# Kernel optimization log

Measured on AMD Instinct MI355X. Metric: run time of the kernel, lower is better.

Reference implementation:

```python
"""Hybrid bidirectional encoder trunk (DEPTH layers) applied to two request batches with shared weights.

Each layer: pre-RMSNorm -> ONE combined input projection whose columns are partitioned into
[q | k | v | ssm-input | attention-gate | ssm-gate]. Branch A is a bidirectional S5-style MIMO
complex-diagonal state-space layer (32 groups of 16 channels, 64-dim complex state per group,
ZOH discretisation, associative scan forward and backward, sum of the two directions, + D*u, then
GELU and a GLU that projects to D_MODEL). Branch B is bidirectional grouped-query attention (16 q /
4 kv heads, head_dim 64) with per-head RMS-normalised q/k and 2-D axial rotary positions over the
token grid (row = t // GRID_W, col = t % GRID_W), swept in 128-query blocks, then projected to
D_MODEL. Branches are merged by per-channel sigmoid gates computed from the normalised input, then
one output projection adds to the residual. Then pre-RMSNorm squared-ReLU MLP (4*D_MODEL).

Inputs:  x_prompt (BATCH, SEQ, D_MODEL), x_sample (DEC_BATCH, DEC_SEQ, D_MODEL), weights stacked
         with a leading DEPTH axis.
Outputs: (y_prompt (BATCH, SEQ, D_MODEL), y_sample (DEC_BATCH, DEC_SEQ, D_MODEL)).
"""
import math
import jax, jax.numpy as jnp
from jax import lax

D_MODEL = 1024
BATCH = 16
SEQ = 4096
DEPTH = 2
DEC_BATCH = 2
DEC_SEQ = 8192

GRID_W = 64
N_Q_HEADS = 16
N_KV_HEADS = 4
HEAD_DIM = 64
Q_BLOCK = 128
ROPE_THETA = 10000.0
AXIS_DIM = HEAD_DIM // 2
Q_WIDTH = N_Q_HEADS * HEAD_DIM
KV_WIDTH = N_KV_HEADS * HEAD_DIM
SSM_WIDTH = 512
SSM_GROUP = 16
N_SSM_GROUPS = SSM_WIDTH // SSM_GROUP
SSM_STATE = 64
N_DIRECTIONS = 2
STEP_MIN = 1e-3
STEP_MAX = 1e-1
D_FF = 4 * D_MODEL
EPS = 1e-6
IN_WIDTH = Q_WIDTH + 2 * KV_WIDTH + SSM_WIDTH + 2 * D_MODEL
SPLIT_POINTS = (
    Q_WIDTH,
    Q_WIDTH + KV_WIDTH,
    Q_WIDTH + 2 * KV_WIDTH,
    Q_WIDTH + 2 * KV_WIDTH + SSM_WIDTH,
    Q_WIDTH + 2 * KV_WIDTH + SSM_WIDTH + D_MODEL,
)


def rms_norm(x, gain):
    xf = x.astype(jnp.float32)
    xf = xf * lax.rsqrt(jnp.mean(xf * xf, axis=-1, keepdims=True) + EPS)
    return (xf * gain.astype(jnp.float32)).astype(x.dtype)


def axial_rope_tables(seq_len):
    """cos/sin of shape (L, HEAD_DIM//2): first AXIS_DIM//2 pairs use the row index,
    the remaining pairs use the column index."""
    rows = seq_len // GRID_W
    row_idx = jnp.broadcast_to(jnp.arange(rows)[:, None], (rows, GRID_W)).reshape(seq_len)
    col_idx = jnp.broadcast_to(jnp.arange(GRID_W)[None, :], (rows, GRID_W)).reshape(seq_len)
    inv_freq = ROPE_THETA ** (-jnp.arange(0, AXIS_DIM, 2, dtype=jnp.float32) / AXIS_DIM)
    ang_r = row_idx.astype(jnp.float32)[:, None] * inv_freq[None, :]
    ang_c = col_idx.astype(jnp.float32)[:, None] * inv_freq[None, :]
    ang = jnp.concatenate([ang_r, ang_c], axis=-1)
    return jnp.cos(ang), jnp.sin(ang)


def apply_axial_rope(x, cos, sin):
    xf = x.astype(jnp.float32).reshape(*x.shape[:-1], HEAD_DIM // 2, 2)
    x1, x2 = xf[..., 0], xf[..., 1]
    c = cos[:, None, :]
    s = sin[:, None, :]
    out = jnp.stack([x1 * c - x2 * s, x1 * s + x2 * c], axis=-1).reshape(x.shape)
    return out.astype(x.dtype)


def gqa_attention(q, k, v):
    """Bidirectional GQA swept over 128-query blocks.
    q (B, L, Hq, Dh), k/v (B, L, Hkv, Dh) -> (B, L, Hq*Dh)."""
    b, l = q.shape[0], q.shape[1]
    rep = N_Q_HEADS // N_KV_HEADS
    n_blocks = l // Q_BLOCK
    qb = q.reshape(b, n_blocks, Q_BLOCK, N_KV_HEADS, rep, HEAD_DIM).transpose(1, 0, 2, 3, 4, 5)
    scale = HEAD_DIM ** -0.5

    def block(q_blk):
        s = jnp.einsum("bqgrd,bkgd->bgrqk", q_blk, k,
                       preferred_element_type=jnp.float32) * scale
        p = jax.nn.softmax(s, axis=-1)
        return jnp.einsum("bgrqk,bkgd->bqgrd", p.astype(v.dtype), v)

    o = lax.map(block, qb)
    return o.transpose(1, 0, 2, 3, 4, 5).reshape(b, l, Q_WIDTH)


def _linear_recurrence(e1, e2):
    a1, x1 = e1
    a2, x2 = e2
    return a1 * a2, a2 * x1 + x2


def s5_bidirectional(u, lam_re, lam_im, log_step, b_re, b_im, c_re, c_im, d_skip):
    """u (B, L, SSM_WIDTH); direction-stacked params: lam (2, G, P), log_step (2, G),
    b (2, G, P, 16), c (2, G, 16, P); d_skip (SSM_WIDTH,). Returns (B, L, SSM_WIDTH)."""
    bsz, l, _ = u.shape
    uf = u.astype(jnp.float32).reshape(bsz, l, N_SSM_GROUPS, SSM_GROUP)
    lam = lax.complex(lam_re.astype(jnp.float32), lam_im.astype(jnp.float32))
    step = jnp.exp(log_step.astype(jnp.float32))
    lam_bar = jnp.exp(lam * step[..., None])
    b = lax.complex(b_re.astype(jnp.float32), b_im.astype(jnp.float32))
    b_bar = ((lam_bar - 1.0) / lam)[..., None] * b
    c = lax.complex(c_re.astype(jnp.float32), c_im.astype(jnp.float32))

    def one_sequence(useq):
        ucx = useq.astype(jnp.complex64)
        outs = []
        for direction, rev in ((0, False), (1, True)):
            bu = jnp.einsum("gpc,lgc->lgp", b_bar[direction], ucx)
            a = jnp.broadcast_to(lam_bar[direction], bu.shape)
            _, h = lax.associative_scan(_linear_recurrence, (a, bu), reverse=rev, axis=0)
            outs.append(jnp.einsum("gcp,lgp->lgc", c[direction], h).real)
        return outs[0] + outs[1]

    y = lax.map(one_sequence, uf)
    y = y + d_skip.astype(jnp.float32).reshape(N_SSM_GROUPS, SSM_GROUP) * uf
    return y.reshape(bsz, l, SSM_WIDTH).astype(u.dtype)


def encoder_layer(x, cos, sin, norm_mix, w_in, q_norm, k_norm, w_attn_proj,
                  lam_re, lam_im, log_step, b_re, b_im, c_re, c_im, d_skip,
                  w_glu_a, w_glu_b, w_out, norm_mlp, w_ff1, w_ff2):
    bsz, l, _ = x.shape
    xn = rms_norm(x, norm_mix)
    proj = xn @ w_in
    q, k, v, u, g_attn, g_ssm = jnp.split(proj, SPLIT_POINTS, axis=-1)

    q = rms_norm(q.reshape(bsz, l, N_Q_HEADS, HEAD_DIM), q_norm)
    k = rms_norm(k.reshape(bsz, l, N_KV_HEADS, HEAD_DIM), k_norm)
    q = apply_axial_rope(q, cos, sin)
    k = apply_axial_rope(k, cos, sin)
    v = v.reshape(bsz, l, N_KV_HEADS, HEAD_DIM)
    attn_out = gqa_attention(q, k, v) @ w_attn_proj

    y = jax.nn.gelu(s5_bidirectional(u, lam_re, lam_im, log_step, b_re, b_im, c_re, c_im, d_skip))
    ssm_out = (y @ w_glu_a) * jax.nn.sigmoid(y @ w_glu_b)

    merged = jax.nn.sigmoid(g_attn) * attn_out + jax.nn.sigmoid(g_ssm) * ssm_out
    x = x + merged @ w_out

    h = rms_norm(x, norm_mlp)
    x = x + jnp.square(jax.nn.relu(h @ w_ff1)) @ w_ff2
    return x


def setup_inputs(seed: int = 0) -> dict:
    key = jax.random.key(seed)
    ks = jax.random.split(key, 24)
    f32 = jnp.float32

    def normal(k, shape, scale):
        return jax.random.normal(k, shape, f32) * scale

    n_idx = jnp.arange(SSM_STATE, dtype=f32)
    lam_shape = (DEPTH, N_DIRECTIONS, N_SSM_GROUPS, SSM_STATE)
    return {
        "x_prompt": jax.random.normal(ks[0], (BATCH, SEQ, D_MODEL), f32),
        "x_sample": jax.random.normal(ks[1], (DEC_BATCH, DEC_SEQ, D_MODEL), f32),
        "norm_mix": 1.0 + normal(ks[2], (DEPTH, D_MODEL), 0.02),
        "w_in": normal(ks[3], (DEPTH, D_MODEL, IN_WIDTH), D_MODEL ** -0.5),
        "q_norm": 1.0 + normal(ks[4], (DEPTH, HEAD_DIM), 0.02),
        "k_norm": 1.0 + normal(ks[5], (DEPTH, HEAD_DIM), 0.02),
        "w_attn_proj": normal(ks[6], (DEPTH, Q_WIDTH, D_MODEL), Q_WIDTH ** -0.5),
        "ssm_lambda_re": -0.5 + normal(ks[7], lam_shape, 0.01),
        "ssm_lambda_im": math.pi * n_idx + normal(ks[8], lam_shape, 0.01),
        "ssm_log_step": jax.random.uniform(ks[9], (DEPTH, N_DIRECTIONS, N_SSM_GROUPS), f32,
                                           math.log(STEP_MIN), math.log(STEP_MAX)),
        "ssm_b_re": normal(ks[10], (DEPTH, N_DIRECTIONS, N_SSM_GROUPS, SSM_STATE, SSM_GROUP), SSM_GROUP ** -0.5),
        "ssm_b_im": normal(ks[11], (DEPTH, N_DIRECTIONS, N_SSM_GROUPS, SSM_STATE, SSM_GROUP), SSM_GROUP ** -0.5),
        "ssm_c_re": normal(ks[12], (DEPTH, N_DIRECTIONS, N_SSM_GROUPS, SSM_GROUP, SSM_STATE), SSM_STATE ** -0.5),
        "ssm_c_im": normal(ks[13], (DEPTH, N_DIRECTIONS, N_SSM_GROUPS, SSM_GROUP, SSM_STATE), SSM_STATE ** -0.5),
        "ssm_d": normal(ks[14], (DEPTH, SSM_WIDTH), 1.0),
        "w_glu_a": normal(ks[15], (DEPTH, SSM_WIDTH, D_MODEL), SSM_WIDTH ** -0.5),
        "w_glu_b": normal(ks[16], (DEPTH, SSM_WIDTH, D_MODEL), SSM_WIDTH ** -0.5),
        "w_out": normal(ks[17], (DEPTH, D_MODEL, D_MODEL), D_MODEL ** -0.5),
        "norm_mlp": 1.0 + normal(ks[18], (DEPTH, D_MODEL), 0.02),
        "w_ff1": normal(ks[19], (DEPTH, D_MODEL, D_FF), D_MODEL ** -0.5),
        "w_ff2": normal(ks[20], (DEPTH, D_FF, D_MODEL), D_FF ** -0.5),
    }


def reference(x_prompt, x_sample, norm_mix, w_in, q_norm, k_norm, w_attn_proj,
              ssm_lambda_re, ssm_lambda_im, ssm_log_step, ssm_b_re, ssm_b_im,
              ssm_c_re, ssm_c_im, ssm_d, w_glu_a, w_glu_b, w_out, norm_mlp, w_ff1, w_ff2):
    def trunk(x):
        cos, sin = axial_rope_tables(x.shape[1])
        for i in range(DEPTH):
            x = encoder_layer(
                x, cos, sin, norm_mix[i], w_in[i], q_norm[i], k_norm[i], w_attn_proj[i],
                ssm_lambda_re[i], ssm_lambda_im[i], ssm_log_step[i], ssm_b_re[i], ssm_b_im[i],
                ssm_c_re[i], ssm_c_im[i], ssm_d[i], w_glu_a[i], w_glu_b[i], w_out[i],
                norm_mlp[i], w_ff1[i], w_ff2[i])
        return x

    y_prompt = trunk(x_prompt)
    y_sample = trunk(x_sample)
    return (y_prompt, y_sample)
```

## Files before the change

kernel.hip:

```cpp
#include <hip/hip_runtime.h>
#include <hip/hip_cooperative_groups.h>
#include <cstdio>
namespace cg = cooperative_groups;

typedef unsigned short u16;
typedef __attribute__((ext_vector_type(8))) short bf16x8;
typedef __attribute__((ext_vector_type(4))) float f32x4;
typedef __attribute__((ext_vector_type(16))) float f32x16;
typedef __attribute__((ext_vector_type(4))) unsigned u32x4;
typedef __attribute__((ext_vector_type(2))) unsigned u32x2;
typedef __attribute__((ext_vector_type(2))) float f32x2;
typedef __attribute__((ext_vector_type(2))) __bf16 bf16v2;

#define DI __device__ __forceinline__
#ifndef PROBE_MASK
#define PROBE_MASK 0
#endif
#ifndef N_LAUNCH_MODE
#define N_LAUNCH_MODE 1
#endif

constexpr int NT = 81920;
constexpr int NTP = 65536;
constexpr int NCH = 2560;
constexpr int ASTR = 768;
constexpr int NPHASE = 22;
constexpr int LDS_BYTES = 131072;

constexpr size_t MiB = 1ull << 20;
constexpr size_t WS_WT_IN = 0;
constexpr size_t WS_WT_AP = 16 * MiB;
constexpr size_t WS_WT_GA = 20 * MiB;
constexpr size_t WS_WT_GB = 22 * MiB;
constexpr size_t WS_WT_OUT = 24 * MiB;
constexpr size_t WS_WT_FF1 = 28 * MiB;
constexpr size_t WS_WT_FF2 = 44 * MiB;
constexpr size_t WS_W1T = 60 * MiB;
constexpr size_t WS_WYT = 76 * MiB;
constexpr size_t WS_LPOW = 124 * MiB;
constexpr size_t WS_BBAR = 127 * MiB;
constexpr size_t WS_KTAB = 128 * MiB;
constexpr size_t WS_ROPE = 132 * MiB;
constexpr size_t WS_XN = 133 * MiB;
constexpr size_t WS_BIG = 293 * MiB;
constexpr size_t WS_Q = WS_BIG;
constexpr size_t WS_K = WS_BIG + 160 * MiB;
constexpr size_t WS_VT = WS_BIG + 200 * MiB;
constexpr size_t WS_ASSM = WS_BIG + 240 * MiB;
constexpr size_t WS_S = WS_BIG + 360 * MiB;
constexpr size_t WS_Y = WS_BIG + 440 * MiB;
constexpr size_t WS_ATTO = WS_BIG + 520 * MiB;
constexpr size_t WS_FF = WS_BIG;
constexpr size_t WS_END = WS_BIG + 680 * MiB;

struct P {
  const float* in[21];
  float* out;
  unsigned char* ws;
  int ph_lo, ph_hi;
};

DI u16 f2bf(float f) { unsigned u = __float_as_uint(f); u += 0x7fffu + ((u >> 16) & 1u); return (u16)(u >> 16); }
DI float bf2f(u16 h) { return __uint_as_float(((unsigned)h) << 16); }
DI unsigned pk2(float a, float b) {
  f32x2 v; v[0] = a; v[1] = b;
  bf16v2 r = __builtin_convertvector(v, bf16v2);
  return __builtin_bit_cast(unsigned, r);
}
DI float sigmoidf_(float x) { return 1.0f / (1.0f + __expf(-x)); }
DI float gelu_tanh(float x) {
  float z = 0.7978845608028654f * (x + 0.044715f * x * x * x);
  float e = __expf(2.0f * z);
  return 0.5f * x * (2.0f - 2.0f / (e + 1.0f));
}


DI void sincos_d(double x, double* sn, double* cs) {
  const double TWO_PI_HI = 6.283185307179586232e+00, TWO_PI_LO = 2.449293598294706414e-16;
  double k = rint(x * 0.15915494309189534561);
  double r = (x - k * TWO_PI_HI) - k * TWO_PI_LO;
  r *= 0.25;
  double r2 = r * r;
  double s = 1.0, c = 1.0;
  s = 1.0 - r2 / (18.0 * 19.0);
  s = 1.0 - r2 / (16.0 * 17.0) * s;
  s = 1.0 - r2 / (14.0 * 15.0) * s;
  s = 1.0 - r2 / (12.0 * 13.0) * s;
  s = 1.0 - r2 / (10.0 * 11.0) * s;
  s = 1.0 - r2 / (8.0 * 9.0) * s;
  s = 1.0 - r2 / (6.0 * 7.0) * s;
  s = 1.0 - r2 / (4.0 * 5.0) * s;
  s = 1.0 - r2 / (2.0 * 3.0) * s;
  s *= r;
  c = 1.0 - r2 / (17.0 * 18.0);
  c = 1.0 - r2 / (15.0 * 16.0) * c;
  c = 1.0 - r2 / (13.0 * 14.0) * c;
  c = 1.0 - r2 / (11.0 * 12.0) * c;
  c = 1.0 - r2 / (9.0 * 10.0) * c;
  c = 1.0 - r2 / (7.0 * 8.0) * c;
  c = 1.0 - r2 / (5.0 * 6.0) * c;
  c = 1.0 - r2 / (3.0 * 4.0) * c;
  c = 1.0 - r2 / (1.0 * 2.0) * c;
  double s2 = 2.0 * s * c, c2 = c * c - s * s;
  *sn = 2.0 * s2 * c2; *cs = c2 * c2 - s2 * s2;
}

DI int opaque_tid() { int t = threadIdx.x; asm volatile("" : "+v"(t)); return t; }
DI const char* sgpr_ptr(const char* p) { asm("" : "+s"(p)); return p; }
#define WAIT_V(n) asm volatile("s_waitcnt vmcnt(" #n ")" ::: "memory")
#define WAIT_L(n) asm volatile("s_waitcnt lgkmcnt(" #n ")" ::: "memory")
#define BAR __builtin_amdgcn_s_barrier()
#define SCHED __builtin_amdgcn_sched_barrier(0)
#define GLDS(gp, lp) __builtin_amdgcn_global_load_lds((const unsigned*)(gp), (unsigned*)(lp), 16, 0, 0)

constexpr int GBK = 64, GHALF = 128, GHT = GHALF * GBK;
DI int lds_byte(int r, int c) {
  int st = (r >> 4) * 2 + (c >> 5), rr = r & 15, cc = c & 31, ob = rr * 64 + cc * 2;
  return st * 1024 + (ob ^ (((ob >> 9) & 1) << 5));
}
DI void stage_rc(int b, int& R, int& C) {
  int st = b / 1024, sb = b % 1024, swz = sb ^ (((sb >> 9) & 1) << 5);
  R = (st >> 1) * 16 + swz / 64; C = (st & 1) * 32 + (swz % 64) / 2;
}

typedef f32x4 AccT[2][2][4][2];

template <class Epi>
DI void gemm_tile(const u16* __restrict__ A, const u16* __restrict__ Bt, const int lda, const int ldb, const int K, Epi&& epi) {
  const int TID = opaque_tid();
  extern __shared__ __attribute__((aligned(16))) unsigned char smem[];
  u16* shm = (u16*)smem;
#define SA(b, h) (shm + ((b) * 2 + (h)) * GHT)
#define SB(b, h) (shm + (4 + (b) * 2 + (h)) * GHT)
  int R0, C0, R1, C1;
  stage_rc(TID * 16, R0, C0);
  stage_rc(TID * 16 + 8192, R1, C1);
  const unsigned voA0 = (unsigned)(R0 * lda + C0) * 2u, voA1 = (unsigned)(R1 * lda + C1) * 2u;
  const unsigned voB0 = (unsigned)(R0 * ldb + C0) * 2u, voB1 = (unsigned)(R1 * ldb + C1) * 2u;
  const int hA = GHALF * lda, hB = GHALF * ldb;
  const unsigned wid_u = __builtin_amdgcn_readfirstlane(TID >> 6);
#define STAGE_A(PTR, half, kt) do { const char* _g = sgpr_ptr((const char*)(A + (size_t)(half) * hA + (size_t)(kt) * GBK)); \
    char* _l = (char*)(PTR) + wid_u * 1024u; \
    GLDS(_g + voA0, _l); GLDS(_g + voA1, _l + 8192); } while (0)
#define STAGE_B(PTR, half, kt) do { const char* _g = sgpr_ptr((const char*)(Bt + (size_t)(half) * hB + (size_t)(kt) * GBK)); \
    char* _l = (char*)(PTR) + wid_u * 1024u; \
    GLDS(_g + voB0, _l); GLDS(_g + voB1, _l + 8192); } while (0)
#define LDA(dst, b, h) for (int m = 0; m < 4; ++m) for (int k = 0; k < 2; ++k) \
    dst[m][k] = *reinterpret_cast<const bf16x8*>((char*)SA(b, h) + lds_byte(wr * 64 + m * 16 + fr, k * 32 + fq * 8))
#define LDB(dst, b, h) for (int n = 0; n < 2; ++n) for (int k = 0; k < 2; ++k) \
    dst[n][k] = *reinterpret_cast<const bf16x8*>((char*)SB(b, h) + lds_byte(wc * 32 + n * 16 + fr, k * 32 + fq * 8))
#define MMA(ai, bj, At, Bq) do { __builtin_amdgcn_s_setprio(1); \
    for (int m = 0; m < 4; ++m) for (int n = 0; n < 2; ++n) for (int k = 0; k < 2; ++k) \
      acc[ai][bj][m][n] = __builtin_amdgcn_mfma_f32_16x16x32_bf16(At[m][k], Bq[n][k], acc[ai][bj][m][n], 0, 0, 0); \
    __builtin_amdgcn_s_setprio(0); } while (0)

  const int wid = TID >> 6, lane = TID & 63, wr = wid >> 2, wc = wid & 3, fr = lane & 15, fq = lane >> 4;
  AccT acc;
#pragma unroll
  for (int a = 0; a < 2; ++a)
#pragma unroll
    for (int b = 0; b < 2; ++b)
#pragma unroll
      for (int m = 0; m < 4; ++m)
#pragma unroll
        for (int n = 0; n < 2; ++n) acc[a][b][m][n] = f32x4{0.f, 0.f, 0.f, 0.f};
  bf16x8 At[4][2], B0[2][2], B1[2][2];
  const int nt = K / GBK;
  STAGE_B(SB(0, 0), 0, 0); STAGE_A(SA(0, 0), 0, 0);
  STAGE_B(SB(0, 1), 1, 0); STAGE_A(SA(0, 1), 1, 0);
  if (wr == 1) BAR;
  WAIT_V(4); BAR;
  STAGE_B(SB(1, 0), 0, 1); STAGE_A(SA(1, 0), 0, 1); STAGE_B(SB(1, 1), 1, 1);
  WAIT_V(6); BAR;
  for (int t = 0; t < nt - 2; t += 2) {
    LDB(B0, 0, 0); SCHED; LDA(At, 0, 0); STAGE_A(SA(1, 1), 1, t + 1);
    WAIT_L(8); BAR; WAIT_L(0); MMA(0, 0, At, B0); BAR; SCHED;
    LDB(B1, 0, 1); STAGE_B(SB(0, 0), 0, t + 2);
    BAR; WAIT_L(0); MMA(0, 1, At, B1); BAR;
    LDA(At, 0, 1); STAGE_A(SA(0, 0), 0, t + 2);
    BAR; WAIT_L(0); MMA(1, 0, At, B0); BAR; SCHED;
    STAGE_B(SB(0, 1), 1, t + 2);
    WAIT_V(6); BAR; MMA(1, 1, At, B1); BAR;
    LDB(B0, 1, 0); SCHED; LDA(At, 1, 0); STAGE_A(SA(0, 1), 1, t + 2);
    WAIT_L(8); BAR; WAIT_L(0); MMA(0, 0, At, B0); BAR; SCHED;
    LDB(B1, 1, 1); STAGE_B(SB(1, 0), 0, t + 3);
    BAR; WAIT_L(0); MMA(0, 1, At, B1); BAR;
    LDA(At, 1, 1); STAGE_A(SA(1, 0), 0, t + 3);
    BAR; WAIT_L(0); MMA(1, 0, At, B0); BAR; SCHED;
    STAGE_B(SB(1, 1), 1, t + 3);
    WAIT_V(6); BAR; MMA(1, 1, At, B1); BAR;
  }
  { LDB(B0, 0, 0); LDA(At, 0, 0); STAGE_A(SA(1, 1), 1, nt - 1);
    BAR; WAIT_L(0); MMA(0, 0, At, B0); BAR;
    LDB(B1, 0, 1); BAR; WAIT_L(0); MMA(0, 1, At, B1); BAR;
    LDA(At, 0, 1); WAIT_V(4); BAR; WAIT_L(0); MMA(1, 0, At, B0); MMA(1, 1, At, B1); BAR; }
  { LDB(B0, 1, 0); LDA(At, 1, 0); WAIT_V(2); BAR; WAIT_L(0); MMA(0, 0, At, B0); BAR;
    LDB(B1, 1, 1); WAIT_V(0); BAR; WAIT_L(0); MMA(0, 1, At, B1); BAR;
    LDA(At, 1, 1); BAR; WAIT_L(0); MMA(1, 0, At, B0); MMA(1, 1, At, B1); BAR; }
  if (wr == 0) BAR;
  epi(acc);
#undef SA
#undef SB
}

template <class F>
DI void epi_for(AccT& acc, F&& f) {
  const int TID = opaque_tid();
  const int _wid = TID >> 6, _lane = TID & 63, _wr = _wid >> 2, _wc = _wid & 3, _fr = _lane & 15, _fq = _lane >> 4;
#pragma unroll
  for (int _ai = 0; _ai < 2; ++_ai)
#pragma unroll
    for (int _bj = 0; _bj < 2; ++_bj)
#pragma unroll
      for (int _m = 0; _m < 4; ++_m)
#pragma unroll
        for (int _n = 0; _n < 2; ++_n)
          f(_ai * 128 + _wr * 64 + _m * 16 + _fq * 4, _bj * 128 + _wc * 32 + _n * 16 + _fr, acc[_ai][_bj][_m][_n]);
}

DI void tile_map(int w, int ntn, int& tm, int& tn) {
  int xcd = w & 7, r = w >> 3;
  tn = r % ntn; tm = (r / ntn) * 8 + xcd;
}

DI void transpose_tile(const float* __restrict__ src, int N, u16* __restrict__ dst, int K, int tk, int tn) {
  const int TID = opaque_tid();
  extern __shared__ __attribute__((aligned(16))) unsigned char smem[];
  float* tile = (float*)smem;
  const int t = TID;
  {
    int rk = t >> 3, cs = (t & 7) * 8;
    const float4* s = (const float4*)(src + (size_t)(tk * 64 + rk) * N + tn * 64 + cs);
    float4 a = s[0], b = s[1];
    float* d = tile + rk * 65 + cs;
    d[0] = a.x; d[1] = a.y; d[2] = a.z; d[3] = a.w; d[4] = b.x; d[5] = b.y; d[6] = b.z; d[7] = b.w;
  }
  __syncthreads();
  {
    int n = t >> 3, ks = (t & 7) * 8;
    u32x4 o;
    o[0] = pk2(tile[(ks + 0) * 65 + n], tile[(ks + 1) * 65 + n]);
    o[1] = pk2(tile[(ks + 2) * 65 + n], tile[(ks + 3) * 65 + n]);
    o[2] = pk2(tile[(ks + 4) * 65 + n], tile[(ks + 5) * 65 + n]);
    o[3] = pk2(tile[(ks + 6) * 65 + n], tile[(ks + 7) * 65 + n]);
    *(u32x4*)(dst + (size_t)(tn * 64 + n) * K + tk * 64 + ks) = o;
  }
  __syncthreads();
}

DI void phase_prep_a(const P& p) {
  const int TID = opaque_tid();
  const int bid = blockIdx.x, nb = gridDim.x;
  for (int w = bid; w < 7680; w += nb) {
    int layer = w / 3840, r = w % 3840;
    const float* src; u16* dst; int K, N, tl;
    if (r < 1024) { src = p.in[3] + (size_t)layer * 1024 * 4096; dst = (u16*)(p.ws + WS_WT_IN) + (size_t)layer * 4096 * 1024; K = 1024; N = 4096; tl = r; }
    else if (r < 1280) { src = p.in[6] + (size_t)layer * 1024 * 1024; dst = (u16*)(p.ws + WS_WT_AP) + (size_t)layer * 1024 * 1024; K = 1024; N = 1024; tl = r - 1024; }
    else if (r < 1408) { src = p.in[15] + (size_t)layer * 512 * 1024; dst = (u16*)(p.ws + WS_WT_GA) + (size_t)layer * 1024 * 512; K = 512; N = 1024; tl = r - 1280; }
    else if (r < 1536) { src = p.in[16] + (size_t)layer * 512 * 1024; dst = (u16*)(p.ws + WS_WT_GB) + (size_t)layer * 1024 * 512; K = 512; N = 1024; tl = r - 1408; }
    else if (r < 1792) { src = p.in[17] + (size_t)layer * 1024 * 1024; dst = (u16*)(p.ws + WS_WT_OUT) + (size_t)layer * 1024 * 1024; K = 1024; N = 1024; tl = r - 1536; }
    else if (r < 2816) { src = p.in[19] + (size_t)layer * 1024 * 4096; dst = (u16*)(p.ws + WS_WT_FF1) + (size_t)layer * 4096 * 1024; K = 1024; N = 4096; tl = r - 1792; }
    else { src = p.in[20] + (size_t)layer * 4096 * 1024; dst = (u16*)(p.ws + WS_WT_FF2) + (size_t)layer * 1024 * 4096; K = 4096; N = 1024; tl = r - 2816; }
    int ntn = N / 64;
    transpose_tile(src, N, dst, K, tl / ntn, tl % ntn);
  }
  const int gtid = bid * blockDim.x + TID, nth = nb * blockDim.x;
  float2* LP = (float2*)(p.ws + WS_LPOW);
  float2* BB = (float2*)(p.ws + WS_BBAR);
  for (int i = gtid; i < 8192; i += nth) {
    int lg = i >> 6;
    double step = exp((double)p.in[9][lg]);
    double lr = p.in[7][i], li = p.in[8][i];
    double zr = lr * step, zi = li * step;
    for (int tau = 0; tau <= 32; ++tau) {
      double e = exp(zr * tau), sn, cs;
      sincos_d(zi * tau, &sn, &cs);
      LP[(size_t)i * 33 + tau] = make_float2((float)(e * cs), (float)(e * sn));
    }
    double e = exp(zr), sn, cs;
    sincos_d(zi, &sn, &cs);
    double nr = e * cs - 1.0, ni = e * sn, den = lr * lr + li * li;
    double fr = (nr * lr + ni * li) / den, fi = (ni * lr - nr * li) / den;
    for (int ci = 0; ci < 16; ++ci) {
      double br = p.in[10][(size_t)i * 16 + ci], bi = p.in[11][(size_t)i * 16 + ci];
      BB[(size_t)i * 16 + ci] = make_float2((float)(fr * br - fi * bi), (float)(fr * bi + fi * br));
    }
  }
  float2* RP = (float2*)(p.ws + WS_ROPE);
  for (int i = gtid; i < 128 * 16; i += nth) {
    int pos = i >> 4, f = i & 15;
    double inv = exp(-(double)(2 * f) / 32.0 * 9.210340371976184);
    double sn, cs;
    sincos_d((double)pos * inv, &sn, &cs);
    RP[i] = make_float2((float)cs, (float)sn);
  }
}

DI void phase_prep_b(const P& p) {
  const int TID = opaque_tid();
  const int gtid = blockIdx.x * blockDim.x + TID, nth = gridDim.x * blockDim.x;
  const float2* LP = (const float2*)(p.ws + WS_LPOW);
  const float2* BB = (const float2*)(p.ws + WS_BBAR);
  float* KT = (float*)(p.ws + WS_KTAB);
  const float* cre = p.in[12];
  const float* cim = p.in[13];
  for (int i = gtid; i < (1 << 20); i += nth) {
    int ci = i & 15, co = (i >> 4) & 15, tau = (i >> 8) & 31, lg = i >> 13;
    float s = 0.f;
    for (int pp = 0; pp < 64; ++pp) {
      float cr = cre[(size_t)(lg * 16 + co) * 64 + pp], cI = cim[(size_t)(lg * 16 + co) * 64 + pp];
      float2 l = LP[(size_t)(lg * 64 + pp) * 33 + tau];
      float2 b = BB[(size_t)(lg * 64 + pp) * 16 + ci];
      float xr = l.x * b.x - l.y * b.y, xi = l.x * b.y + l.y * b.x;
      s += cr * xr - cI * xi;
    }
    KT[i] = s;
  }
  u16* W1 = (u16*)(p.ws + WS_W1T);
  for (int i = gtid; i < (1 << 23); i += nth) {
    int k = i & 511, n = (i >> 9) & 255, g = (i >> 17) & 31, layer = i >> 22;
    int dir = n >> 7, pp = (n >> 1) & 63, ri = n & 1, s = k >> 4, ci = k & 15;
    int e = dir ? s : 31 - s;
    int lg = (layer * 2 + dir) * 32 + g;
    float2 l = LP[(size_t)(lg * 64 + pp) * 33 + e];
    float2 b = BB[(size_t)(lg * 64 + pp) * 16 + ci];
    float v = ri ? (l.x * b.y + l.y * b.x) : (l.x * b.x - l.y * b.y);
    W1[i] = f2bf(v);
  }
  u16* WY = (u16*)(p.ws + WS_WYT);
  for (int i = gtid; i < (1 << 23); i += nth) {
    int kk = i & 255, n = (i >> 8) & 511, g = (i >> 17) & 31, layer = i >> 22;
    int t = n >> 4, co = n & 15, dir = kk >> 7, pp = (kk >> 1) & 63, ri = kk & 1;
    int e = dir ? 32 - t : t + 1;
    int lg = (layer * 2 + dir) * 32 + g;
    float cr = cre[(size_t)(lg * 16 + co) * 64 + pp], cI = cim[(size_t)(lg * 16 + co) * 64 + pp];
    float2 l = LP[(size_t)(lg * 64 + pp) * 33 + e];
    float v = ri ? -(cr * l.y + cI * l.x) : (cr * l.x - cI * l.y);
    WY[((size_t)((layer * 32 + g) * 512 + n)) * ASTR + 512 + kk] = f2bf(v);
  }
}

DI void phase_prep_c(const P& p) {
  const int TID = opaque_tid();
  const int gtid = blockIdx.x * blockDim.x + TID, nth = gridDim.x * blockDim.x;
  const float* KT = (const float*)(p.ws + WS_KTAB);
  u16* WY = (u16*)(p.ws + WS_WYT);
  for (int i = gtid; i < (1 << 21); i += nth) {
    int k8 = i & 63, n = (i >> 6) & 511, g = (i >> 15) & 31, layer = i >> 20;
    int t = n >> 4, co = n & 15, s = k8 >> 1, ci0 = (k8 & 1) * 8;
    int tau = t - s;
    float v[8];
    if (tau > 0) {
      const float* q = KT + ((((size_t)(layer * 2 + 0) * 32 + g) * 32 + tau) * 16 + co) * 16 + ci0;
#pragma unroll
      for (int j = 0; j < 8; ++j) v[j] = q[j];
    } else if (tau < 0) {
      const float* q = KT + ((((size_t)(layer * 2 + 1) * 32 + g) * 32 - tau) * 16 + co) * 16 + ci0;
#pragma unroll
      for (int j = 0; j < 8; ++j) v[j] = q[j];
    } else {
      const float* q0 = KT + ((((size_t)(layer * 2 + 0) * 32 + g) * 32) * 16 + co) * 16 + ci0;
      const float* q1 = KT + ((((size_t)(layer * 2 + 1) * 32 + g) * 32) * 16 + co) * 16 + ci0;
#pragma unroll
      for (int j = 0; j < 8; ++j) v[j] = q0[j] + q1[j];
    }
    u32x4 o;
    o[0] = pk2(v[0], v[1]); o[1] = pk2(v[2], v[3]); o[2] = pk2(v[4], v[5]); o[3] = pk2(v[6], v[7]);
    *(u32x4*)(WY + ((size_t)((layer * 32 + g) * 512 + n)) * ASTR + k8 * 8) = o;
  }
}

DI const float* xrow(const P& p, int layer, int tok) {
  if (layer == 0) return tok < NTP ? p.in[0] + (size_t)tok * 1024 : p.in[1] + (size_t)(tok - NTP) * 1024;
  return p.out + (size_t)tok * 1024;
}
DI void phase_norm(const P& p, const float* __restrict__ src0, const float* __restrict__ src1, const float* __restrict__ gain) {
  const int TID = opaque_tid();
  const int lane = TID & 63, wave = TID >> 6;
  u16* XN = (u16*)(p.ws + WS_XN);
  float4 g4[4];
#pragma unroll
  for (int i = 0; i < 4; ++i) g4[i] = *(const float4*)(gain + i * 256 + lane * 4);
  for (int tok = blockIdx.x * 8 + wave; tok < NT; tok += gridDim.x * 8) {
    const float* x = tok < NTP ? src0 + (size_t)tok * 1024 : src1 + (size_t)(tok - NTP) * 1024;
    float4 v[4];
    float ss = 0.f;
#pragma unroll
    for (int i = 0; i < 4; ++i) {
      v[i] = *(const float4*)(x + i * 256 + lane * 4);
      ss += v[i].x * v[i].x + v[i].y * v[i].y + v[i].z * v[i].z + v[i].w * v[i].w;
    }
#pragma unroll
    for (int o = 32; o >= 1; o >>= 1) ss += __shfl_xor(ss, o);
    float rstd = rsqrtf(ss * (1.0f / 1024.0f) + 1e-6f);
#pragma unroll
    for (int i = 0; i < 4; ++i) {
      u32x2 o;
      o[0] = pk2(v[i].x * rstd * g4[i].x, v[i].y * rstd * g4[i].y);
      o[1] = pk2(v[i].z * rstd * g4[i].z, v[i].w * rstd * g4[i].w);
      *(u32x2*)(XN + (size_t)tok * 1024 + i * 256 + lane * 4) = o;
    }
  }
}

DI void phase_scan(const P& p, int layer) {
  const int TID = opaque_tid();
  const int gtid = blockIdx.x * blockDim.x + TID, nth = gridDim.x * blockDim.x;
  const float2* LP = (const float2*)(p.ws + WS_LPOW);
  for (int i = gtid; i < 18 * 4096; i += nth) {
    int pp = i & 63, dir = (i >> 6) & 1, g = (i >> 7) & 31, seq = i >> 12;
    int c0 = seq < 16 ? seq * 128 : 2048 + (seq - 16) * 256;
    int nc = seq < 16 ? 128 : 256;
    float2 a = LP[(size_t)(((layer * 2 + dir) * 32 + g) * 64 + pp) * 33 + 32];
    const float2* S = (const float2*)(p.ws + WS_S) + ((size_t)(g * NCH + c0) * 256 + dir * 128 + pp * 2) / 2;
    unsigned* H = (unsigned*)((u16*)(p.ws + WS_ASSM) + (size_t)(g * NCH + c0) * ASTR + 512 + dir * 128 + pp * 2);
    float hr = 0.f, hi = 0.f;
    if (dir == 0) {
#pragma unroll 8
      for (int c = 0; c < nc; ++c) {
        H[(size_t)c * (ASTR / 2)] = pk2(hr, hi);
        float2 s = S[(size_t)c * 128];
        float nr = a.x * hr - a.y * hi + s.x;
        hi = a.x * hi + a.y * hr + s.y;
        hr = nr;
      }
    } else {
#pragma unroll 8
      for (int c = nc - 1; c >= 0; --c) {
        H[(size_t)c * (ASTR / 2)] = pk2(hr, hi);
        float2 s = S[(size_t)c * 128];
        float nr = a.x * hr - a.y * hi + s.x;
        hi = a.x * hi + a.y * hr + s.y;
        hr = nr;
      }
    }
  }
}

#define MFMA32(a, b, c) __builtin_amdgcn_mfma_f32_32x32x16_bf16((a), (b), (c), 0, 0, 0)
DI void attn_item(const P& p, int seq_start, int L, int head, int qb) {
  const int TID = opaque_tid();
  extern __shared__ __attribute__((aligned(16))) unsigned char smem[];
  const u16* Q = (const u16*)(p.ws + WS_Q);
  const u16* KB = (const u16*)(p.ws + WS_K);
  const u16* VT = (const u16*)(p.ws + WS_VT);
  u16* O = (u16*)(p.ws + WS_ATTO);
  const int tid = TID, wave = tid >> 6, lane = tid & 63, r = lane & 31, h = lane >> 5;
  const int kvh = head >> 2;
  const int q0 = seq_start + qb * 512 + wave * 64;
  bf16x8 qf[2][4];
#pragma unroll
  for (int nt = 0; nt < 2; ++nt)
#pragma unroll
    for (int ds = 0; ds < 4; ++ds)
      qf[nt][ds] = *(const bf16x8*)(Q + (size_t)(q0 + nt * 32 + r) * 1024 + head * 64 + ds * 16 + h * 8);
  const int srow = tid >> 3, spos = tid & 7, scc = spos ^ ((srow >> 1) & 7);
  const u16* kg = KB + ((size_t)kvh * NT + seq_start + srow) * 64 + scc * 8;
  const u16* vg = VT + (size_t)(kvh * 64 + srow) * NT + seq_start + scc * 8;
  unsigned char* ldst = smem + tid * 16;
  const int nkt = L >> 6;
  const int pr = ((r >> 4) * 16) + (((r >> 2) & 1) * 8) + (((r >> 3) & 1) * 4) + (r & 3);
  int koff[4], voff[4];
#pragma unroll
  for (int ds = 0; ds < 4; ++ds) koff[ds] = pr * 128 + (((ds * 2 + h) ^ ((pr >> 1) & 7)) << 4);
#pragma unroll
  for (int c = 0; c < 4; ++c) voff[c] = 8192 + r * 128 + (((c * 2 + h) ^ ((r >> 1) & 7)) << 4);

  f32x16 o[2][2];
#pragma unroll
  for (int a = 0; a < 2; ++a)
#pragma unroll
    for (int b = 0; b < 2; ++b)
#pragma unroll
      for (int j = 0; j < 16; ++j) o[a][b][j] = 0.f;
  float mrun[2] = {-1e30f, -1e30f}, lrun[2] = {0.f, 0.f};

  GLDS(kg, ldst); GLDS(vg, ldst + 8192);
  GLDS(kg + 64 * 64, ldst + 16384); GLDS(vg + 64, ldst + 16384 + 8192);
  int bcur = 0;
  for (int t = 0; t < nkt; ++t) {
    if (t + 1 < nkt) { WAIT_V(2); } else { WAIT_V(0); }
    BAR;
    if (t + 2 < nkt) {
      int bn = bcur + 2; if (bn >= 3) bn -= 3;
      GLDS(kg + (size_t)(t + 2) * 64 * 64, ldst + bn * 16384);
      GLDS(vg + (t + 2) * 64, ldst + bn * 16384 + 8192);
    }
    const unsigned char* kb = smem + bcur * 16384;
    f32x16 s[2][2];
#pragma unroll
    for (int a = 0; a < 2; ++a)
#pragma unroll
      for (int b = 0; b < 2; ++b)
#pragma unroll
        for (int j = 0; j < 16; ++j) s[a][b][j] = 0.f;
#pragma unroll
    for (int ds = 0; ds < 4; ++ds)
#pragma unroll
      for (int kt = 0; kt < 2; ++kt) {
        bf16x8 kf = *(const bf16x8*)(kb + koff[ds] + kt * 4096);
#pragma unroll
        for (int nt = 0; nt < 2; ++nt) s[kt][nt] = MFMA32(kf, qf[nt][ds], s[kt][nt]);
      }
#pragma unroll
    for (int nt = 0; nt < 2; ++nt) {
      float mx = s[0][nt][0];
#pragma unroll
      for (int j = 1; j < 16; ++j) mx = fmaxf(mx, s[0][nt][j]);
#pragma unroll
      for (int j = 0; j < 16; ++j) mx = fmaxf(mx, s[1][nt][j]);
      mx = fmaxf(mx, __shfl_xor(mx, 32));
      float mnew = fmaxf(mrun[nt], mx);
      float alpha = __builtin_amdgcn_exp2f(mrun[nt] - mnew);
      mrun[nt] = mnew;
      float sum = 0.f;
#pragma unroll
      for (int kt = 0; kt < 2; ++kt)
#pragma unroll
        for (int j = 0; j < 16; ++j) { float pv = __builtin_amdgcn_exp2f(s[kt][nt][j] - mnew); s[kt][nt][j] = pv; sum += pv; }
      lrun[nt] = lrun[nt] * alpha + sum;
#pragma unroll
      for (int mt = 0; mt < 2; ++mt)
#pragma unroll
        for (int j = 0; j < 16; ++j) o[mt][nt][j] *= alpha;
    }
#pragma unroll
    for (int kt = 0; kt < 2; ++kt)
#pragma unroll
      for (int s2 = 0; s2 < 2; ++s2) {
        bf16x8 pf[2];
#pragma unroll
        for (int nt = 0; nt < 2; ++nt) {
          u32x4 pk;
#pragma unroll
          for (int i = 0; i < 4; ++i) pk[i] = pk2(s[kt][nt][s2 * 8 + 2 * i], s[kt][nt][s2 * 8 + 2 * i + 1]);
          pf[nt] = __builtin_bit_cast(bf16x8, pk);
        }
#pragma unroll
        for (int mt = 0; mt < 2; ++mt) {
          bf16x8 vf = *(const bf16x8*)(kb + voff[kt * 2 + s2] + mt * 4096);
#pragma unroll
          for (int nt = 0; nt < 2; ++nt) o[mt][nt] = MFMA32(vf, pf[nt], o[mt][nt]);
        }
      }
    bcur = bcur + 1; if (bcur >= 3) bcur = 0;
  }
#pragma unroll
  for (int nt = 0; nt < 2; ++nt) {
    float l = lrun[nt] + __shfl_xor(lrun[nt], 32);
    float inv = 1.0f / l;
    const int tok = q0 + nt * 32 + r;
#pragma unroll
    for (int mt = 0; mt < 2; ++mt)
#pragma unroll
      for (int jg = 0; jg < 4; ++jg) {
        u32x2 ov;
        ov[0] = pk2(o[mt][nt][jg * 4 + 0] * inv, o[mt][nt][jg * 4 + 1] * inv);
        ov[1] = pk2(o[mt][nt][jg * 4 + 2] * inv, o[mt][nt][jg * 4 + 3] * inv);
        *(u32x2*)(O + (size_t)tok * 1024 + head * 64 + mt * 32 + jg * 8 + h * 4) = ov;
      }
  }
  WAIT_L(0);
  BAR;
}


enum { EK_P1 = 0, EK_S, EK_Y, EK_M0, EK_M1, EK_M2, EK_M3, EK_M4, EK_OUT, EK_FF1, EK_FF2 };
struct Job {
  const u16* A; const u16* Bt;
  int lda, ldb, K, kind, tm, tn, layer;
};

DI void epi_p1(const P& p, const Job& jb, AccT& acc) {
  const int TID = opaque_tid();
  const int ft = jb.tm, tt = jb.tn, layer = jb.layer;
  u16* Q = (u16*)(p.ws + WS_Q);
  u16* KB = (u16*)(p.ws + WS_K);
  u16* VT = (u16*)(p.ws + WS_VT);
  u16* AS = (u16*)(p.ws + WS_ASSM);
  const float* qn = p.in[4] + layer * 64;
  const float* kn = p.in[5] + layer * 64;
  const float2* RP = (const float2*)(p.ws + WS_ROPE);
  const int wid = TID >> 6, lane = TID & 63, wr = wid >> 2, wc = wid & 3, fr = lane & 15, fq = lane >> 4;
#pragma unroll
  for (int ai = 0; ai < 2; ++ai) {
    const int fb = ft * 256 + ai * 128 + wr * 64;
#pragma unroll
    for (int bj = 0; bj < 2; ++bj)
#pragma unroll
      for (int n = 0; n < 2; ++n) {
        const int tok = tt * 256 + bj * 128 + wc * 32 + n * 16 + fr;
        if (ft < 5) {
          float ss = 0.f;
#pragma unroll
          for (int m = 0; m < 4; ++m)
#pragma unroll
            for (int j = 0; j < 4; ++j) { float a = acc[ai][bj][m][n][j]; ss += a * a; }
          ss += __shfl_xor(ss, 16);
          ss += __shfl_xor(ss, 32);
          float rstd = rsqrtf(ss * (1.0f / 64.0f) + 1e-6f);
          const float* gn = (ft < 4) ? qn : kn;
          if (ft < 4) rstd *= 0.125f * 1.4426950408889634f;
          const int pos = tok < NTP ? (tok & 4095) : ((tok - NTP) & 8191);
          const int prow = pos >> 6, pcol = pos & 63;
#pragma unroll
          for (int m = 0; m < 4; ++m) {
            const int d0 = m * 16 + fq * 4;
            const float4 g4 = *(const float4*)(gn + d0);
            float v0 = acc[ai][bj][m][n][0] * rstd * g4.x, v1 = acc[ai][bj][m][n][1] * rstd * g4.y;
            float v2 = acc[ai][bj][m][n][2] * rstd * g4.z, v3 = acc[ai][bj][m][n][3] * rstd * g4.w;
            const int i0 = (m & 1) * 8 + fq * 2;
            const float2* rp = RP + ((m < 2) ? prow : pcol) * 16 + i0;
            float2 cs0 = rp[0], cs1 = rp[1];
            u32x2 o;
            o[0] = pk2(v0 * cs0.x - v1 * cs0.y, v0 * cs0.y + v1 * cs0.x);
            o[1] = pk2(v2 * cs1.x - v3 * cs1.y, v2 * cs1.y + v3 * cs1.x);
            if (ft < 4) *(u32x2*)(Q + (size_t)tok * 1024 + fb + d0) = o;
            else *(u32x2*)(KB + ((size_t)((fb - 1024) >> 6) * NT + tok) * 64 + d0) = o;
          }
        } else if (ft == 5) {
          const int kvh = (fb - 1280) >> 6;
#pragma unroll
          for (int m = 0; m < 4; ++m)
#pragma unroll
            for (int j = 0; j < 4; ++j)
              VT[(size_t)(kvh * 64 + m * 16 + fq * 4 + j) * NT + tok] = f2bf(acc[ai][bj][m][n][j]);
        } else {
#pragma unroll
          for (int m = 0; m < 4; ++m) {
            const int g = ((fb - 1536) >> 4) + m;
            u32x2 o;
            o[0] = pk2(acc[ai][bj][m][n][0], acc[ai][bj][m][n][1]);
            o[1] = pk2(acc[ai][bj][m][n][2], acc[ai][bj][m][n][3]);
            *(u32x2*)(AS + ((size_t)g * NCH + (tok >> 5)) * ASTR + (tok & 31) * 16 + fq * 4) = o;
          }
        }
      }
  }
}

DI u32x2 ld8(const u16* q) { return *(const u32x2*)q; }
DI float bflo(unsigned u) { return __uint_as_float(u << 16); }
DI float bfhi(unsigned u) { return __uint_as_float(u & 0xffff0000u); }

DI void run_epilogue(const P& p, const Job& jb, AccT& acc) {
  const int tm = jb.tm, tn = jb.tn, layer = jb.layer;
  switch (jb.kind) {
    case EK_P1: epi_p1(p, jb, acc); break;
    case EK_S: {
      float* Sg = (float*)(p.ws + WS_S) + (size_t)tn * 256 * 256;
      epi_for(acc, [&](const int row0, const int col, const f32x4 v) {
        *(f32x4*)(Sg + (size_t)col * 256 + row0) = v;
      });
    } break;
    case EK_Y: {
      const int g = tn / 10;
      const u16* Ug = jb.Bt;
      u16* Y = (u16*)(p.ws + WS_Y);
      const float* dsk = p.in[14] + layer * 512 + g * 16;
      const int ch0 = (tn % 10) * 256;
      epi_for(acc, [&](const int row0, const int col, const f32x4 v) {
        const int r = tm * 256 + row0;
        const int t = r >> 4, co = r & 15;
        const f32x4 dv = *(const f32x4*)(dsk + co);
        const u32x2 u = ld8(Ug + (size_t)col * ASTR + r);
        u32x2 o;
        o[0] = pk2(gelu_tanh(v[0] + dv[0] * bflo(u[0])), gelu_tanh(v[1] + dv[1] * bfhi(u[0])));
        o[1] = pk2(gelu_tanh(v[2] + dv[2] * bflo(u[1])), gelu_tanh(v[3] + dv[3] * bfhi(u[1])));
        *(u32x2*)(Y + ((size_t)(ch0 + col) * 32 + t) * 512 + g * 16 + co) = o;
      });
    } break;
    case EK_M0: case EK_M1: case EK_M2: case EK_M3: case EK_M4: {
      u16* t1 = (u16*)(p.ws + WS_Q) + (size_t)tn * 256 * 1024 + tm * 256;
      u16* t2 = (u16*)(p.ws + WS_ASSM) + (size_t)tn * 256 * 1024 + tm * 256;
      const int kind = jb.kind;
      epi_for(acc, [&](const int row0, const int col, const f32x4 v) {
        const size_t o = (size_t)col * 1024 + row0;
        f32x4 r;
        if (kind == EK_M0 || kind == EK_M3) {
#pragma unroll
          for (int j = 0; j < 4; ++j) r[j] = sigmoidf_(v[j]);
        } else {
          const u32x2 a = ld8(t1 + o);
          const float a0 = bflo(a[0]), a1 = bfhi(a[0]), a2 = bflo(a[1]), a3 = bfhi(a[1]);
          if (kind == EK_M1) { r[0] = v[0] * a0; r[1] = v[1] * a1; r[2] = v[2] * a2; r[3] = v[3] * a3; }
          else if (kind == EK_M2) { r[0] = sigmoidf_(v[0]) * a0; r[1] = sigmoidf_(v[1]) * a1; r[2] = sigmoidf_(v[2]) * a2; r[3] = sigmoidf_(v[3]) * a3; }
          else {
            const u32x2 b = ld8(t2 + o);
            r[0] = bflo(b[0]) * v[0] + a0; r[1] = bfhi(b[0]) * v[1] + a1; r[2] = bflo(b[1]) * v[2] + a2; r[3] = bfhi(b[1]) * v[3] + a3;
          }
        }
        u32x2 w; w[0] = pk2(r[0], r[1]); w[1] = pk2(r[2], r[3]);
        if (kind == EK_M3) *(u32x2*)(t2 + o) = w; else *(u32x2*)(t1 + o) = w;
      });
    } break;
    case EK_OUT: {
      epi_for(acc, [&](const int row0, const int col, const f32x4 v) {
        const int tok = tn * 256 + col, c = tm * 256 + row0;
        const f32x4 x = *(const f32x4*)(xrow(p, layer, tok) + c);
        *(f32x4*)(p.out + (size_t)tok * 1024 + c) = x + v;
      });
    } break;
    case EK_FF1: {
      u16* f = (u16*)(p.ws + WS_FF) + (size_t)tn * 256 * 4096 + tm * 256;
      epi_for(acc, [&](const int row0, const int col, const f32x4 v) {
        const float a0 = fmaxf(v[0], 0.f), a1 = fmaxf(v[1], 0.f), a2 = fmaxf(v[2], 0.f), a3 = fmaxf(v[3], 0.f);
        u32x2 w; w[0] = pk2(a0 * a0, a1 * a1); w[1] = pk2(a2 * a2, a3 * a3);
        *(u32x2*)(f + (size_t)col * 4096 + row0) = w;
      });
    } break;
    case EK_FF2: {
      float* o = p.out + (size_t)tn * 256 * 1024 + tm * 256;
      epi_for(acc, [&](const int row0, const int col, const f32x4 v) {
        f32x4* q = (f32x4*)(o + (size_t)col * 1024 + row0);
        *q = *q + v;
      });
    } break;
  }
}

DI void make_job(const P& p, int layer, int s, int w, int step, Job& jb) {
  const u16* XN = (const u16*)(p.ws + WS_XN);
  jb.layer = layer;
  if (s == 1) {
    int g = w / 10;
    jb.A = (const u16*)(p.ws + WS_W1T) + ((size_t)layer * 32 + g) * 256 * 512;
    jb.Bt = (const u16*)(p.ws + WS_ASSM) + (size_t)w * 256 * ASTR;
    jb.lda = 512; jb.ldb = ASTR; jb.K = 512; jb.kind = EK_S; jb.tm = 0; jb.tn = w;
    return;
  }
  if (s == 3) {
    int gc = w >> 1, rt = w & 1, g = gc / 10;
    jb.A = (const u16*)(p.ws + WS_WYT) + (((size_t)layer * 32 + g) * 512 + rt * 256) * ASTR;
    jb.Bt = (const u16*)(p.ws + WS_ASSM) + (size_t)gc * 256 * ASTR;
    jb.lda = ASTR; jb.ldb = ASTR; jb.K = ASTR; jb.kind = EK_Y; jb.tm = rt; jb.tn = gc;
    return;
  }
  const int nft = (s == 0) ? 8 : (s == 7) ? 16 : 4;
  int tt, ft; tile_map(w, nft, tt, ft);
  jb.tm = ft; jb.tn = tt;
  jb.lda = 1024; jb.ldb = 1024; jb.K = 1024;
  if (s == 0) {
    jb.A = (const u16*)(p.ws + WS_WT_IN) + (size_t)layer * 4096 * 1024 + (size_t)ft * 256 * 1024;
    jb.Bt = XN + (size_t)tt * 256 * 1024; jb.kind = EK_P1;
  } else if (s == 4) {
    jb.kind = EK_M0 + step;
    if (step < 2) {
      jb.A = (const u16*)(p.ws + (step == 0 ? WS_WT_GB : WS_WT_GA)) + (size_t)layer * 1024 * 512 + (size_t)ft * 256 * 512;
      jb.Bt = (const u16*)(p.ws + WS_Y) + (size_t)tt * 256 * 512;
      jb.lda = 512; jb.ldb = 512; jb.K = 512;
    } else if (step < 4) {
      jb.A = (const u16*)(p.ws + WS_WT_IN) + (size_t)layer * 4096 * 1024 + (size_t)((step == 2 ? 3072 : 2048) + ft * 256) * 1024;
      jb.Bt = XN + (size_t)tt * 256 * 1024;
    } else {
      jb.A = (const u16*)(p.ws + WS_WT_AP) + (size_t)layer * 1024 * 1024 + (size_t)ft * 256 * 1024;
      jb.Bt = (const u16*)(p.ws + WS_ATTO) + (size_t)tt * 256 * 1024;
    }
  } else if (s == 5) {
    jb.A = (const u16*)(p.ws + WS_WT_OUT) + (size_t)layer * 1024 * 1024 + (size_t)ft * 256 * 1024;
    jb.Bt = (const u16*)(p.ws + WS_Q) + (size_t)tt * 256 * 1024; jb.kind = EK_OUT;
  } else if (s == 7) {
    jb.A = (const u16*)(p.ws + WS_WT_FF1) + (size_t)layer * 4096 * 1024 + (size_t)ft * 256 * 1024;
    jb.Bt = XN + (size_t)tt * 256 * 1024; jb.kind = EK_FF1;
  } else {
    jb.A = (const u16*)(p.ws + WS_WT_FF2) + (size_t)layer * 1024 * 4096 + (size_t)ft * 256 * 4096;
    jb.Bt = (const u16*)(p.ws + WS_FF) + (size_t)tt * 256 * 4096;
    jb.lda = 4096; jb.ldb = 4096; jb.K = 4096; jb.kind = EK_FF2;
  }
}

DI void phase_jobs(const P& p, int layer, int s) {
  int nitems, nsteps = 1, nattn = 0;
  switch (s) {
    case 0: nitems = 2560; break;
    case 1: nitems = 320; break;
    case 3: nitems = 3200; nattn = 2560; break;
    case 4: nitems = 1280; nsteps = 5; break;
    case 5: nitems = 1280; break;
    case 7: nitems = 5120; break;
    default: nitems = 1280; break;
  }
  for (int w = blockIdx.x; w < nitems; w += gridDim.x) {
    if (w < nattn) {
      int seq_start, L, head, qb;
      if (w < 512) {
        int xcd = w & 7, r = w >> 3;
        int seq = xcd >> 2, kvh = xcd & 3;
        seq_start = NTP + seq * 8192; L = 8192; head = kvh * 4 + (r >> 4); qb = r & 15;
      } else {
        int w2 = w - 512, xcd = w2 & 7, r = w2 >> 3;
        int grp = (r >> 5) * 8 + xcd, within = r & 31;
        int seq = grp >> 2, kvh = grp & 3;
        seq_start = seq * 4096; L = 4096; head = kvh * 4 + (within >> 3); qb = within & 7;
      }
      attn_item(p, seq_start, L, head, qb);
    } else {
      for (int step = 0; step < nsteps; ++step) {
        Job jb;
        make_job(p, layer, s, w - nattn, step, jb);
        gemm_tile(jb.A, jb.Bt, jb.lda, jb.ldb, jb.K, [&](AccT& acc) { run_epilogue(p, jb, acc); });
      }
    }
  }
}

DI void run_phase(const P& p, int ph) {
  if (ph == 0) { phase_prep_a(p); return; }
  if (ph == 1) { phase_prep_b(p); return; }
  if (ph == 2) { phase_prep_c(p); phase_norm(p, p.in[0], p.in[1], p.in[2]); return; }
  int layer = (ph - 3) / 10, s = (ph - 3) % 10;
  if (s == 2) phase_scan(p, layer);
  else if (s == 6) phase_norm(p, p.out, p.out + (size_t)NTP * 1024, p.in[18] + layer * 1024);
  else if (s == 9) phase_norm(p, p.out, p.out + (size_t)NTP * 1024, p.in[2] + (layer + 1) * 1024);
  else phase_jobs(p, layer, s);
}

__global__ void __launch_bounds__(512, 2) mega_coop(P p) {
  cg::grid_group grid = cg::this_grid();
  for (int ph = p.ph_lo; ph < p.ph_hi; ++ph) {
    run_phase(p, ph);
#if PROBE_MASK
    {
      const int s_ = ph < 3 ? -1 : (ph - 3) % 10;
      bool rep = false;
      if ((PROBE_MASK & 1) && s_ == 3) rep = true;
      if ((PROBE_MASK & 2) && (s_ == 0 || s_ == 4 || s_ == 7)) rep = true;
      if ((PROBE_MASK & 4) && (ph < 3 || s_ == 1 || s_ == 2 || s_ == 6 || s_ == 9)) rep = true;
      if (rep) run_phase(p, ph);
    }
#endif
    if (ph + 1 < p.ph_hi) grid.sync();
  }
}
#if N_LAUNCH_MODE == 0
__global__ void __launch_bounds__(512, 2) mega_one(P p) {
  run_phase(p, p.ph_lo);
}
#endif

extern "C" void kernel_launch(void* const* d_in, const int* in_sizes, int n_in, void* d_out, int out_size, void* d_ws, size_t ws_size,
                              hipStream_t stream) {
  static int grid = 0;
  if (grid == 0) {
    if (n_in != 21 || ws_size < WS_END) { fprintf(stderr, "kernel_launch: unexpected n_in %d / ws_size %zu (need %zu)\n", n_in, ws_size, (size_t)WS_END); grid = -1; return; }
    int dev = 0, cus = 0, per_cu = 0;
    hipGetDevice(&dev);
    hipDeviceGetAttribute(&cus, hipDeviceAttributeMultiprocessorCount, dev);
    hipFuncSetAttribute((const void*)mega_coop, hipFuncAttributeMaxDynamicSharedMemorySize, LDS_BYTES);
#if N_LAUNCH_MODE == 0
    hipFuncSetAttribute((const void*)mega_one, hipFuncAttributeMaxDynamicSharedMemorySize, LDS_BYTES);
#endif
    hipOccupancyMaxActiveBlocksPerMultiprocessor(&per_cu, (const void*)mega_coop, 512, LDS_BYTES);
    if (per_cu < 1) { fprintf(stderr, "kernel_launch: occupancy query says %d blocks/CU\n", per_cu); per_cu = 1; }
    (void)hipGetLastError();
    grid = cus * 1;
  }
  if (grid < 0) return;
  P p{};
  for (int i = 0; i < 21; ++i) p.in[i] = (const float*)d_in[i];
  p.out = (float*)d_out;
  p.ws = (unsigned char*)d_ws;
#if N_LAUNCH_MODE == 1
  p.ph_lo = 0; p.ph_hi = NPHASE;
  void* args[] = {&p};
  hipError_t e = hipLaunchCooperativeKernel((const void*)mega_coop, dim3(grid), dim3(512), args, LDS_BYTES, stream);
  if (e != hipSuccess) fprintf(stderr, "cooperative launch failed: %s (grid %d)\n", hipGetErrorString(e), grid);
#else
  for (int ph = 0; ph < NPHASE; ++ph) {
    p.ph_lo = ph; p.ph_hi = ph + 1;
    hipLaunchKernelGGL(mega_one, dim3(grid), dim3(512), LDS_BYTES, stream, p);
  }
#endif
}
```

Before: 11.77 ms.

## Restructure attention inner loop with lazy softmax rescale and split key sub-tiles

Splits each 64-key tile into two 32-key sub-iterations processed with a non-unrolled loop, so only one score accumulator pair is live, which lowers register pressure. The running max is folded into the MFMA accumulator initialisation (scores start at -mrun), and rescaling of the output and running sum happens only when some wave's max drifts beyond a threshold, skipping most exp/multiply work. V offsets are computed from a compact base plus XOR instead of a per-lane array, and Q fragments are pinned in registers. This risks numerical range issues if scores grow between rescales, and the extra branch and loop overhead add some cost.

After: 11.59 ms. No clear change (-1.5%).

```diff
diff --git a/kernel.hip b/kernel.hip
--- a/kernel.hip
+++ b/kernel.hip
@@ -454,17 +454,21 @@
 #pragma unroll
     for (int ds = 0; ds < 4; ++ds)
       qf[nt][ds] = *(const bf16x8*)(Q + (size_t)(q0 + nt * 32 + r) * 1024 + head * 64 + ds * 16 + h * 8);
+#pragma unroll
+  for (int nt = 0; nt < 2; ++nt)
+#pragma unroll
+    for (int ds = 0; ds < 4; ++ds) asm volatile("" ::"v"(qf[nt][ds]));
   const int srow = tid >> 3, spos = tid & 7, scc = spos ^ ((srow >> 1) & 7);
   const u16* kg = KB + ((size_t)kvh * NT + seq_start + srow) * 64 + scc * 8;
   const u16* vg = VT + (size_t)(kvh * 64 + srow) * NT + seq_start + scc * 8;
   unsigned char* ldst = smem + tid * 16;
   const int nkt = L >> 6;
   const int pr = ((r >> 4) * 16) + (((r >> 2) & 1) * 8) + (((r >> 3) & 1) * 4) + (r & 3);
-  int koff[4], voff[4];
+  int koff[4];
 #pragma unroll
   for (int ds = 0; ds < 4; ++ds) koff[ds] = pr * 128 + (((ds * 2 + h) ^ ((pr >> 1) & 7)) << 4);
-#pragma unroll
-  for (int c = 0; c < 4; ++c) voff[c] = 8192 + r * 128 + (((c * 2 + h) ^ ((r >> 1) & 7)) << 4);
+  const int vxh = ((r >> 1) & 7) >> 1;
+  const int vbase = 8192 + r * 128 + ((h ^ ((r >> 1) & 1)) << 4);
 
   f32x16 o[2][2];
 #pragma unroll
@@ -473,7 +477,7 @@
     for (int b = 0; b < 2; ++b)
 #pragma unroll
       for (int j = 0; j < 16; ++j) o[a][b][j] = 0.f;
-  float mrun[2] = {-1e30f, -1e30f}, lrun[2] = {0.f, 0.f};
+  float mrun[2] = {0.f, 0.f}, lrun[2] = {0.f, 0.f};
 
   GLDS(kg, ldst); GLDS(vg, ldst + 8192);
   GLDS(kg + 64 * 64, ldst + 16384); GLDS(vg + 64, ldst + 16384 + 8192);
@@ -487,45 +491,55 @@
       GLDS(vg + (t + 2) * 64, ldst + bn * 16384 + 8192);
     }
     const unsigned char* kb = smem + bcur * 16384;
-    f32x16 s[2][2];
-#pragma unroll
-    for (int a = 0; a < 2; ++a)
-#pragma unroll
-      for (int b = 0; b < 2; ++b)
-#pragma unroll
-        for (int j = 0; j < 16; ++j) s[a][b][j] = 0.f;
-#pragma unroll
-    for (int ds = 0; ds < 4; ++ds)
-#pragma unroll
-      for (int kt = 0; kt < 2; ++kt) {
-        bf16x8 kf = *(const bf16x8*)(kb + koff[ds] + kt * 4096);
-#pragma unroll
-        for (int nt = 0; nt < 2; ++nt) s[kt][nt] = MFMA32(kf, qf[nt][ds], s[kt][nt]);
-      }
-#pragma unroll
-    for (int nt = 0; nt < 2; ++nt) {
-      float mx = s[0][nt][0];
-#pragma unroll
-      for (int j = 1; j < 16; ++j) mx = fmaxf(mx, s[0][nt][j]);
-#pragma unroll
-      for (int j = 0; j < 16; ++j) mx = fmaxf(mx, s[1][nt][j]);
-      mx = fmaxf(mx, __shfl_xor(mx, 32));
-      float mnew = fmaxf(mrun[nt], mx);
-      float alpha = __builtin_amdgcn_exp2f(mrun[nt] - mnew);
-      mrun[nt] = mnew;
-      float sum = 0.f;
-#pragma unroll
-      for (int kt = 0; kt < 2; ++kt)
-#pragma unroll
-        for (int j = 0; j < 16; ++j) { float pv = __builtin_amdgcn_exp2f(s[kt][nt][j] - mnew); s[kt][nt][j] = pv; sum += pv; }
-      lrun[nt] = lrun[nt] * alpha + sum;
-#pragma unroll
-      for (int mt = 0; mt < 2; ++mt)
-#pragma unroll
-        for (int j = 0; j < 16; ++j) o[mt][nt][j] *= alpha;
-    }
-#pragma unroll
-    for (int kt = 0; kt < 2; ++kt)
+#pragma unroll 1
+    for (int kt = 0; kt < 2; ++kt) {
+      bf16x8 kf[4], vf[2][2];
+#pragma unroll
+      for (int ds = 0; ds < 4; ++ds) kf[ds] = *(const bf16x8*)(kb + koff[ds] + kt * 4096);
+#pragma unroll
+      for (int s2 = 0; s2 < 2; ++s2)
+#pragma unroll
+        for (int mt = 0; mt < 2; ++mt) vf[s2][mt] = *(const bf16x8*)(kb + vbase + (((kt * 2 + s2) ^ vxh) << 5) + mt * 4096);
+      f32x16 sc[2];
+#pragma unroll
+      for (int nt = 0; nt < 2; ++nt)
+#pragma unroll
+        for (int j = 0; j < 16; ++j) sc[nt][j] = -mrun[nt];
+#pragma unroll
+      for (int ds = 0; ds < 4; ++ds)
+#pragma unroll
+        for (int nt = 0; nt < 2; ++nt) sc[nt] = MFMA32(kf[ds], qf[nt][ds], sc[nt]);
+      float mx[2];
+#pragma unroll
+      for (int nt = 0; nt < 2; ++nt) {
+        float m0 = sc[nt][0];
+#pragma unroll
+        for (int j = 1; j < 16; ++j) m0 = fmaxf(m0, sc[nt][j]);
+        mx[nt] = m0;
+      }
+      if (__any((fabsf(mx[0]) > 16.0f) | (fabsf(mx[1]) > 16.0f))) {
+#pragma unroll
+        for (int nt = 0; nt < 2; ++nt) {
+          const float mp = fmaxf(mx[nt], __shfl_xor(mx[nt], 32));
+          const float dm = (fabsf(mp) > 12.0f) ? mp : 0.0f;
+          const float alpha = __builtin_amdgcn_exp2f(-dm);
+          mrun[nt] += dm;
+          lrun[nt] *= alpha;
+#pragma unroll
+          for (int j = 0; j < 16; ++j) sc[nt][j] -= dm;
+#pragma unroll
+          for (int mt = 0; mt < 2; ++mt)
+#pragma unroll
+            for (int j = 0; j < 16; ++j) o[mt][nt][j] *= alpha;
+        }
+      }
+#pragma unroll
+      for (int nt = 0; nt < 2; ++nt) {
+        float sum = 0.f;
+#pragma unroll
+        for (int j = 0; j < 16; ++j) { float pv = __builtin_amdgcn_exp2f(sc[nt][j]); sc[nt][j] = pv; sum += pv; }
+        lrun[nt] += sum;
+      }
 #pragma unroll
       for (int s2 = 0; s2 < 2; ++s2) {
         bf16x8 pf[2];
@@ -533,16 +547,15 @@
         for (int nt = 0; nt < 2; ++nt) {
           u32x4 pk;
 #pragma unroll
-          for (int i = 0; i < 4; ++i) pk[i] = pk2(s[kt][nt][s2 * 8 + 2 * i], s[kt][nt][s2 * 8 + 2 * i + 1]);
+          for (int i = 0; i < 4; ++i) pk[i] = pk2(sc[nt][s2 * 8 + 2 * i], sc[nt][s2 * 8 + 2 * i + 1]);
           pf[nt] = __builtin_bit_cast(bf16x8, pk);
         }
 #pragma unroll
-        for (int mt = 0; mt < 2; ++mt) {
-          bf16x8 vf = *(const bf16x8*)(kb + voff[kt * 2 + s2] + mt * 4096);
-#pragma unroll
-          for (int nt = 0; nt < 2; ++nt) o[mt][nt] = MFMA32(vf, pf[nt], o[mt][nt]);
-        }
-      }
+        for (int mt = 0; mt < 2; ++mt)
+#pragma unroll
+          for (int nt = 0; nt < 2; ++nt) o[mt][nt] = MFMA32(vf[s2][mt], pf[nt], o[mt][nt]);
+      }
+    }
     bcur = bcur + 1; if (bcur >= 3) bcur = 0;
   }
 #pragma unroll
```
